# Performance work log

Measured on AMD Instinct MI355X. Metric: run time of the kernel, lower is better.

Reference implementation:

```python
"""Hybrid decoder trunk: parallel head groups (Hymba-style) of a chunked gated-DeltaNet linear attention
and a causal multi-scale pooling mixer sharing one combined input projection and one output projection,
followed by a gated MLP with a causal depthwise convolution (ConvFFN), pre-RMSNorm, plain residual adds
and one final RMSNorm.

Inputs:  x (BATCH, SEQ, D_MODEL) float32, per-layer parameters stacked over a leading DEPTH axis.
Output:  (BATCH, SEQ, D_MODEL).
"""
import math
import jax, jax.numpy as jnp
from jax import lax

D_MODEL = 2048
BATCH = 4
SEQ = 2048
DEPTH = 1

MIX_WIDTH = D_MODEL
DN_WIDTH = MIX_WIDTH // 2
DN_HEAD_DIM = 128
DN_HEADS = DN_WIDTH // DN_HEAD_DIM
POOL_WIDTH = MIX_WIDTH - DN_WIDTH
POOL_WINDOWS = (2, 4, 8, 16)
POOL_GROUPS = len(POOL_WINDOWS)
POOL_GROUP_DIM = POOL_WIDTH // POOL_GROUPS
SHORT_CONV = 4
CHUNK = 64
D_FF = 5632
FFN_CONV = 3
EPS = 1e-6
IN_WIDTH = 4 * DN_WIDTH + 2 * DN_HEADS + POOL_WIDTH


def rms_norm(x, w):
    xf = x.astype(jnp.float32)
    y = xf * lax.rsqrt(jnp.mean(xf * xf, axis=-1, keepdims=True) + EPS)
    return (y * w.astype(jnp.float32)).astype(x.dtype)


def l2norm(x):
    return x * lax.rsqrt(jnp.sum(x * x, axis=-1, keepdims=True) + EPS)


def causal_dwconv(x, w, b=None):
    K = w.shape[0]
    S = x.shape[1]
    xp = jnp.pad(x, ((0, 0), (K - 1, 0), (0, 0)))
    y = w[0] * xp[:, :S]
    for j in range(1, K):
        y = y + w[j] * xp[:, j:j + S]
    if b is not None:
        y = y + b
    return y


def chunk_gated_delta_rule(q, k, v, beta, g):
    """Gated delta rule S_t = exp(g_t)(I - b_t k_t k_t^T) S_{t-1} + b_t k_t v_t^T, o_t = S_t^T q_t.
    q,k (B,H,S,dk) l2-normalised, v (B,H,S,dv), beta,g (B,H,S); all float32. Returns (B,H,S,dv)."""
    B, H, S, dk = q.shape
    dv = v.shape[-1]
    n = S // CHUNK
    q = q * (dk ** -0.5)
    rs = lambda t: t.reshape(B, H, n, CHUNK, *t.shape[3:])
    q, k, v, beta, g = rs(q), rs(k), rs(v), rs(beta), rs(g)
    g = jnp.cumsum(g, axis=-1)
    k_beta = k * beta[..., None]
    v_beta = v * beta[..., None]
    idx = jnp.arange(CHUNK)
    causal = idx[:, None] >= idx[None, :]
    strict = idx[:, None] > idx[None, :]
    decay = jnp.exp(jnp.where(causal, g[..., :, None] - g[..., None, :], -jnp.inf))
    L = jnp.where(strict, jnp.einsum('bhncd,bhnmd->bhncm', k_beta, k) * decay, 0.0)
    eye = jnp.eye(CHUNK, dtype=q.dtype)
    rhs = jnp.concatenate([v_beta, k_beta * jnp.exp(g)[..., None]], axis=-1)
    sol = lax.linalg.triangular_solve(L + eye, rhs, left_side=True, lower=True, unit_diagonal=True)
    value, k_cum = sol[..., :dv], sol[..., dv:]
    qk = jnp.einsum('bhncd,bhnmd->bhncm', q, k) * decay
    q_g = q * jnp.exp(g)[..., None]
    k_tail = k * jnp.exp(g[..., -1:] - g)[..., None]
    g_last = jnp.exp(g[..., -1])
    xs = tuple(jnp.moveaxis(t, 2, 0) for t in (qk, q_g, k_tail, value, k_cum, g_last))

    def step(state, inp):
        qk_c, qg_c, kt_c, v_c, kc_c, gl_c = inp
        v_new = v_c - jnp.einsum('bhcd,bhde->bhce', kc_c, state)
        o = jnp.einsum('bhcd,bhde->bhce', qg_c, state) + jnp.einsum('bhcm,bhme->bhce', qk_c, v_new)
        state = state * gl_c[..., None, None] + jnp.einsum('bhcd,bhce->bhde', kt_c, v_new)
        return state, o

    state0 = jnp.zeros((B, H, dk, dv), dtype=q.dtype)
    _, o = lax.scan(step, state0, xs)
    return jnp.moveaxis(o, 0, 2).reshape(B, H, S, dv)


def multiscale_pool(u, pool_w, pool_scale):
    """Causal PoolFormer token mixer: per channel group, trailing-window mean (window 2/4/8/16,
    cumulative-sum form, count excludes padding) minus the token, per-group linear map, per-channel scale."""
    B, S, _ = u.shape
    uf = u.astype(jnp.float32).reshape(B, S, POOL_GROUPS, POOL_GROUP_DIM)
    csum = jnp.cumsum(uf, axis=1)
    pos = jnp.arange(1, S + 1, dtype=jnp.float32)[None, :, None]
    pooled = []
    for gi, w in enumerate(POOL_WINDOWS):
        c = csum[:, :, gi]
        prev = jnp.pad(c, ((0, 0), (w, 0), (0, 0)))[:, :S]
        pooled.append((c - prev) / jnp.minimum(pos, float(w)) - uf[:, :, gi])
    d = jnp.stack(pooled, axis=2)
    y = jnp.einsum('bsgc,gcd->bsgd', d, pool_w.astype(jnp.float32)).reshape(B, S, POOL_WIDTH)
    return (y * pool_scale.astype(jnp.float32)).astype(u.dtype)


def hybrid_layer(x, norm1_w, w_in, conv_qkv_w, a_log, dt_bias, out_norm_w, pool_w, pool_scale,
                 w_out, norm2_w, w_up, conv_ffn_w, conv_ffn_b, w_down):
    B, S, _ = x.shape
    f32 = jnp.float32
    h = rms_norm(x, norm1_w)
    proj = h @ w_in
    cuts = [3 * DN_WIDTH, 4 * DN_WIDTH, 4 * DN_WIDTH + DN_HEADS, 4 * DN_WIDTH + 2 * DN_HEADS]
    qkv, z, beta_logit, a_logit, u = jnp.split(proj, cuts, axis=-1)
    qkv = jax.nn.silu(causal_dwconv(qkv, conv_qkv_w))
    q, k, v = jnp.split(qkv, 3, axis=-1)
    to_heads = lambda t: t.reshape(B, S, DN_HEADS, DN_HEAD_DIM).transpose(0, 2, 1, 3).astype(f32)
    q = l2norm(to_heads(q))
    k = l2norm(to_heads(k))
    v = to_heads(v)
    beta = jax.nn.sigmoid(beta_logit.astype(f32)).transpose(0, 2, 1)
    g = (-jnp.exp(a_log.astype(f32)) *
         jax.nn.softplus(a_logit.astype(f32) + dt_bias.astype(f32))).transpose(0, 2, 1)
    o = chunk_gated_delta_rule(q, k, v, beta, g).transpose(0, 2, 1, 3)
    o = rms_norm(o, out_norm_w) * jax.nn.silu(z.reshape(B, S, DN_HEADS, DN_HEAD_DIM).astype(f32))
    o_dn = o.reshape(B, S, DN_WIDTH).astype(x.dtype)
    o_pool = multiscale_pool(u, pool_w, pool_scale)
    x = x + jnp.concatenate([o_dn, o_pool], axis=-1) @ w_out
    h = rms_norm(x, norm2_w)
    up = causal_dwconv(h @ w_up, conv_ffn_w, conv_ffn_b)
    gate, val = jnp.split(up, 2, axis=-1)
    x = x + (jax.nn.silu(gate) * val) @ w_down
    return x


def setup_inputs(seed: int = 0) -> dict:
    key = jax.random.key(seed)
    ks = jax.random.split(key, 17)
    nrm = lambda k, shape, s: jax.random.normal(k, shape, dtype=jnp.float32) * s
    L = DEPTH
    dt = jnp.exp(jax.random.uniform(ks[5], (L, DN_HEADS), minval=math.log(1e-3), maxval=math.log(0.1)))
    return {
        "x": nrm(ks[0], (BATCH, SEQ, D_MODEL), 1.0),
        "norm1_w": 1.0 + nrm(ks[1], (L, D_MODEL), 0.02),
        "w_in": nrm(ks[2], (L, D_MODEL, IN_WIDTH), D_MODEL ** -0.5),
        "conv_qkv_w": nrm(ks[3], (L, SHORT_CONV, 3 * DN_WIDTH), SHORT_CONV ** -0.5),
        "a_log": jnp.log(jax.random.uniform(ks[4], (L, DN_HEADS), minval=1.0, maxval=16.0)),
        "dt_bias": dt + jnp.log(-jnp.expm1(-dt)),
        "out_norm_w": 1.0 + nrm(ks[6], (L, DN_HEAD_DIM), 0.02),
        "pool_w": nrm(ks[7], (L, POOL_GROUPS, POOL_GROUP_DIM, POOL_GROUP_DIM), POOL_GROUP_DIM ** -0.5),
        "pool_scale": 1.0 + nrm(ks[8], (L, POOL_WIDTH), 0.02),
        "w_out": nrm(ks[9], (L, MIX_WIDTH, D_MODEL), MIX_WIDTH ** -0.5),
        "norm2_w": 1.0 + nrm(ks[10], (L, D_MODEL), 0.02),
        "w_up": nrm(ks[11], (L, D_MODEL, 2 * D_FF), D_MODEL ** -0.5),
        "conv_ffn_w": nrm(ks[12], (L, FFN_CONV, 2 * D_FF), FFN_CONV ** -0.5),
        "conv_ffn_b": nrm(ks[13], (L, 2 * D_FF), 0.01),
        "w_down": nrm(ks[14], (L, D_FF, D_MODEL), D_FF ** -0.5),
        "final_norm_w": 1.0 + nrm(ks[15], (D_MODEL,), 0.02),
    }


def reference(x, norm1_w, w_in, conv_qkv_w, a_log, dt_bias, out_norm_w, pool_w, pool_scale,
              w_out, norm2_w, w_up, conv_ffn_w, conv_ffn_b, w_down, final_norm_w):
    for l in range(DEPTH):
        x = hybrid_layer(x, norm1_w[l], w_in[l], conv_qkv_w[l], a_log[l], dt_bias[l], out_norm_w[l],
                         pool_w[l], pool_scale[l], w_out[l], norm2_w[l], w_up[l], conv_ffn_w[l],
                         conv_ffn_b[l], w_down[l])
    return rms_norm(x, final_norm_w)
```

## Files before the change

kernel.hip:

```cpp
#include <hip/hip_runtime.h>
#include <hip/hip_cooperative_groups.h>
#include <cstdio>
#include <cstdint>
namespace cg = cooperative_groups;

#ifndef ONE_LAUNCH
#define ONE_LAUNCH 1
#endif

#ifndef PLIST
#define PLIST 0,1,2,3,4,5,6,7,8
#endif
#define LAS __attribute__((address_space(3)))
typedef unsigned short bf16_t;
typedef short bf16x8 __attribute__((ext_vector_type(8)));
typedef float f32x4 __attribute__((ext_vector_type(4)));
typedef float f32x2 __attribute__((ext_vector_type(2)));
typedef float f32x16 __attribute__((ext_vector_type(16)));
typedef unsigned u32x4 __attribute__((ext_vector_type(4)));
typedef unsigned u32x2 __attribute__((ext_vector_type(2)));
typedef __bf16 bf16x2_t __attribute__((ext_vector_type(2)));

__device__ __forceinline__ unsigned pk2(float lo, float hi) { f32x2 v = {lo, hi}; bf16x2_t r = __builtin_convertvector(v, bf16x2_t); return __builtin_bit_cast(unsigned, r); }
__device__ __forceinline__ float bflo(unsigned w) { return __uint_as_float(w << 16); }
// ... 199 lines not shown
#undef PG8_LDB
#undef PG8_MMA
#undef PG8_WAIT_V
#undef PG8_WAIT_L
#undef PG8_BAR
#undef PG8_SCHED
}
}

struct EpiProj {
    static constexpr bool PERM = true;
    bf16_t* P; float* logits; const float* rstd;
    __device__ __forceinline__ void operator()(const f32x4 (&acc)[2][2][4][2], const pg8::Unit& u, int wr, int wc, int fr, int fq) const {
        const int row0 = u.pm * 256 + wr * 64 + fr;
        if (u.pn < 20) {
            const int col0 = u.pn * 256 + wc * 32 + 8 * fq;
#pragma unroll
            for (int ai = 0; ai < 2; ++ai)
#pragma unroll
                for (int m = 0; m < 4; ++m) { const int row = row0 + ai * 128 + m * 16; const float rs = rstd[row]; bf16_t* rowp = P + (size_t)row * NPROJ + col0;
#pragma unroll
                    for (int bj = 0; bj < 2; ++bj) { const f32x4 v0 = acc[ai][bj][m][0] * rs, v1 = acc[ai][bj][m][1] * rs;
                        u32x4 w; w.x = pk2(v0[0], v0[1]); w.y = pk2(v0[2], v0[3]); w.z = pk2(v1[0], v1[1]); w.w = pk2(v1[2], v1[3]);
                        *(u32x4*)(rowp + bj * 128) = w; } }
        } else if (wc == 0 && fq < 2) {
#pragma unroll
            for (int ai = 0; ai < 2; ++ai)
#pragma unroll
                for (int m = 0; m < 4; ++m) { const int row = row0 + ai * 128 + m * 16; const float rs = rstd[row]; float* lp = logits + (size_t)row * 16 + 8 * fq;
                    *(f32x4*)lp = acc[ai][0][m][0] * rs; *(f32x4*)(lp + 4) = acc[ai][0][m][1] * rs; }
        }
    }
};
struct EpiBf {
    static constexpr bool PERM = true;
    bf16_t* O; int ldc; int colbase; const float* ssq;
    __device__ __forceinline__ void operator()(const f32x4 (&acc)[2][2][4][2], const pg8::Unit& u, int wr, int wc, int fr, int fq) const {
        const int row0 = u.pm * 256 + wr * 64 + fr; const int col0 = colbase + u.pn * 256 + wc * 32 + 8 * fq;
#pragma unroll
        for (int ai = 0; ai < 2; ++ai)
#pragma unroll
            for (int m = 0; m < 4; ++m) { const int row = row0 + ai * 128 + m * 16; const float rs = ssq ? rsqrtf(ssq[row] * (1.0f / DM) + EPS) : 1.0f; bf16_t* rowp = O + (size_t)row * ldc + col0;
#pragma unroll
                for (int bj = 0; bj < 2; ++bj) { const f32x4 v0 = acc[ai][bj][m][0] * rs, v1 = acc[ai][bj][m][1] * rs;
                    u32x4 w; w.x = pk2(v0[0], v0[1]); w.y = pk2(v0[2], v0[3]); w.z = pk2(v1[0], v1[1]); w.w = pk2(v1[2], v1[3]);
                    *(u32x4*)(rowp + bj * 128) = w; } }
    }
};
struct EpiRes {
    static constexpr bool PERM = false;
    const float* base; float* out; bf16_t* ob; float* ssq;
    __device__ __forceinline__ void operator()(const f32x4 (&acc)[2][2][4][2], const pg8::Unit& u, int wr, int wc, int fr, int fq) const {
        const int row0 = u.pm * 256 + wr * 64 + fr, col0 = u.pn * 256 + wc * 32 + 4 * fq;
#pragma unroll
        for (int ai = 0; ai < 2; ++ai)
#pragma unroll
            for (int m = 0; m < 4; ++m) { const int row = row0 + ai * 128 + m * 16; const size_t off = (size_t)row * DM + col0; float ss = 0.f;
#pragma unroll
                for (int bj = 0; bj < 2; ++bj)
#pragma unroll
                    for (int n = 0; n < 2; ++n) { const f32x4 b = *(const f32x4*)(base + off + bj * 128 + n * 16); const f32x4 v = b + acc[ai][bj][m][n];
                        *(f32x4*)(out + off + bj * 128 + n * 16) = v; ss += (v[0] * v[0] + v[1] * v[1]) + (v[2] * v[2] + v[3] * v[3]);
                        if (ob) { u32x2 w; w.x = pk2(v[0], v[1]); w.y = pk2(v[2], v[3]); *(u32x2*)(ob + off + bj * 128 + n * 16) = w; } }
                ss += __shfl_xor(ss, 16); ss += __shfl_xor(ss, 32);
                if (fq == 0) atomicAdd(ssq + row, ss);
                asm volatile("" ::: "memory"); }
    }
};

struct Params { const float* in[16]; float* out; unsigned char* ws; int ph_lo, ph_hi; };
enum { I_X = 0, I_N1W, I_WIN, I_CONVQ, I_ALOG, I_DTB, I_ONW, I_POOLW, I_POOLS, I_WOUT, I_N2W, I_WUP, I_CONVF, I_CONVFB, I_WDOWN, I_FNW };

__device__ __forceinline__ void tr_item(const float* W, int ldw, int col0, int nvalid, bf16_t* WT, int ldk, int row0, int k0, const float* kscale, const float* nscale, LAS float* scr, int lane) {
    const int n = lane & 31;
#pragma unroll 8
    for (int i = 0; i < 32; ++i) { const int kk = 2 * i + (lane >> 5); float v = (n < nvalid) ? W[(size_t)(k0 + kk) * ldw + col0 + n] : 0.f; if (kscale) v *= kscale[k0 + kk]; scr[kk * 33 + n] = v; }
    asm volatile("s_waitcnt lgkmcnt(0)" ::: "memory");
    const int c = lane & 7;
#pragma unroll
    for (int j = 0; j < 4; ++j) { const int nn = (lane >> 3) + 8 * j; const LAS float* s = scr + (8 * c) * 33 + nn; const float sc = nscale ? nscale[nn] : 1.0f;
        u32x4 o; o.x = pk2(s[0 * 33] * sc, s[1 * 33] * sc); o.y = pk2(s[2 * 33] * sc, s[3 * 33] * sc); o.z = pk2(s[4 * 33] * sc, s[5 * 33] * sc); o.w = pk2(s[6 * 33] * sc, s[7 * 33] * sc);
        *(u32x4*)(WT + (size_t)(row0 + nn) * ldk + k0 + 8 * c) = o; }
    asm volatile("s_waitcnt lgkmcnt(0)" ::: "memory");
}

__device__ __forceinline__ void tr64_item(const float* W, int ldw, int col0, bf16_t* WT, int ldk, int row0, int k0, const float* kscale, const float* nscale, LAS float* scr, int lane) {
    f32x4 v[16];
    const int l15 = lane & 15, lq = lane >> 4;
#pragma unroll
    for (int i = 0; i < 16; ++i) v[i] = *(const f32x4*)(W + (size_t)(k0 + 4 * i + lq) * ldw + col0 + 4 * l15);
    if (kscale) {
#pragma unroll
        for (int i = 0; i < 16; ++i) v[i] = v[i] * kscale[k0 + 4 * i + lq];
    }
#pragma unroll
    for (int i = 0; i < 16; ++i) { LAS float* d = scr + (4 * i + lq) * 65 + 4 * l15; d[0] = v[i][0]; d[1] = v[i][1]; d[2] = v[i][2]; d[3] = v[i][3]; }
    asm volatile("s_waitcnt lgkmcnt(0)" ::: "memory");
    const int c = lane & 7;
#pragma unroll
    for (int j = 0; j < 8; ++j) { const int nn = (lane >> 3) + 8 * j; const LAS float* sp = scr + (8 * c) * 65 + nn; const float sc = nscale ? nscale[nn] : 1.0f;
        u32x4 o; o.x = pk2(sp[0 * 65] * sc, sp[1 * 65] * sc); o.y = pk2(sp[2 * 65] * sc, sp[3 * 65] * sc); o.z = pk2(sp[4 * 65] * sc, sp[5 * 65] * sc); o.w = pk2(sp[6 * 65] * sc, sp[7 * 65] * sc);
        *(u32x4*)(WT + (size_t)(row0 + nn) * ldk + k0 + 8 * c) = o; }
    asm volatile("s_waitcnt lgkmcnt(0)" ::: "memory");
}
__device__ __forceinline__ float wave_sum(float v) {
#pragma unroll
    for (int o = 1; o < 64; o <<= 1) v += __shfl_xor(v, o);
    return v;
}
__device__ __forceinline__ void phase_prep(const Params& p, LAS unsigned char* lds) {
    const int tid = threadIdx.x, lane = tid & 63, wave = tid >> 6;
    const int gw = blockIdx.x * 8 + wave, NGW = gridDim.x * 8;
    unsigned char* ws = p.ws;
    LAS float* scr = (LAS float*)(lds + wave * 16640);
    bf16_t* WinT = (bf16_t*)(ws + OFF_WIN); bf16_t* WoutT = (bf16_t*)(ws + OFF_WOUT); bf16_t* PoolT = (bf16_t*)(ws + OFF_POOLT);
    constexpr int I_A = 32 * 64, I_B = 32 * 16, I_C = 32, I_O = 32 * 32, I_P = 64;
    constexpr int NIT = I_A + I_B + I_C + I_O + I_P;
    for (int it = gw; it < NIT; it += NGW) {
        int r = it;
        if (r < I_A) { const int kb = r / 64, nb = r % 64; tr64_item(p.in[I_WIN], INW, 64 * nb, WinT, DM, 64 * nb, 64 * kb, p.in[I_N1W], nullptr, scr, lane); continue; } r -= I_A;
        if (r < I_B) { const int kb = r / 16, nb = r % 16; tr64_item(p.in[I_WIN], INW, 4112 + 64 * nb, WinT, DM, 4096 + 64 * nb, 64 * kb, p.in[I_N1W], nullptr, scr, lane); continue; } r -= I_B;
        if (r < I_C) { tr_item(p.in[I_WIN], INW, 4096, 16, WinT, DM, 5120, 64 * r, p.in[I_N1W], nullptr, scr, lane); continue; } r -= I_C;
        if (r < I_O) { const int kb = r / 32, nb = r % 32; tr64_item(p.in[I_WOUT], DM, 64 * nb, WoutT, DM, 64 * nb, 64 * kb, nullptr, nullptr, scr, lane); continue; } r -= I_O;
        { const int g = r / 16, kb = (r % 16) / 4, nb = r % 4; tr64_item(p.in[I_POOLW] + (size_t)g * 65536, 256, 64 * nb, PoolT + (size_t)g * 65536, 256, 64 * nb, 64 * kb, nullptr, p.in[I_POOLS] + g * 256 + 64 * nb, scr, lane); }
    }
    { u32x4* z = (u32x4*)(WinT + (size_t)5152 * DM); const int nz = (N1 - 5152) * DM / 8;
      for (int i = blockIdx.x * 512 + tid; i < nz; i += gridDim.x * 512) z[i] = (u32x4){0u, 0u, 0u, 0u}; }
    { float* z = (float*)(ws + OFF_SSQ2); for (int i = blockIdx.x * 512 + tid; i < 2 * MTOK; i += gridDim.x * 512) z[i] = 0.f; }
    bf16_t* XB = (bf16_t*)(ws + OFF_XB); float* rstd1 = (float*)(ws + OFF_RSTD1);
    for (int m = gw; m < MTOK; m += NGW) {
        const f32x4* xr = (const f32x4*)(p.in[I_X] + (size_t)m * DM) + lane; f32x4 v[8]; float s = 0.f;
#pragma unroll
        for (int j = 0; j < 8; ++j) { v[j] = xr[64 * j]; s += (v[j][0] * v[j][0] + v[j][1] * v[j][1]) + (v[j][2] * v[j][2] + v[j][3] * v[j][3]); }
        s = wave_sum(s);
        if (lane == 0) rstd1[m] = rsqrtf(s * (1.0f / DM) + EPS);
        u32x2* o = (u32x2*)(XB + (size_t)m * DM) + lane;
#pragma unroll
        for (int j = 0; j < 8; ++j) { u32x2 w; w.x = pk2(v[j][0], v[j][1]); w.y = pk2(v[j][2], v[j][3]); o[64 * j] = w; }
    }
}


__device__ __forceinline__ void phase_prep2(const Params& p, LAS unsigned char* lds, int vw, int nvw) {
    const int lane = threadIdx.x & 63, wave = threadIdx.x >> 6;
    LAS float* scr = (LAS float*)(lds + wave * 16640);
    bf16_t* WupT = (bf16_t*)(p.ws + OFF_WUP); bf16_t* WdownT = (bf16_t*)(p.ws + OFF_WDOWN);
    constexpr int I_U = 32 * 176, I_D = 88 * 32;
    for (int it = vw; it < I_U + I_D; it += nvw) {
        if (it < I_U) { const int kb = it / 176, nb = it % 176; tr64_item(p.in[I_WUP], NUP, 64 * nb, WupT, DM, 64 * nb, 64 * kb, p.in[I_N2W], nullptr, scr, lane); }
        else { const int r = it - I_U, kb = r / 32, nb = r % 32; tr64_item(p.in[I_WDOWN], DM, 64 * nb, WdownT, DFF, 64 * nb, 64 * kb, nullptr, nullptr, scr, lane); }
    }
}

constexpr int CP_Q = 0, CP_K = 33792, CP_V = 67584, CP_L = 101376, CP_MISC = 118784;
__device__ __forceinline__ void chunk_prep(const Params& p, LAS unsigned char* lds, int item) {
    const int tid = threadIdx.x, lane = tid & 63, wave = tid >> 6;
    const int b = item >> 8, h = (item >> 5) & 7, n = item & 31;
    const int t0 = b * SEQ + n * CH, tl0 = n * CH;
    unsigned char* ws = p.ws;
    const bf16_t* proj = (const bf16_t*)(ws + OFF_PROJ);
    const float* logits = (const float*)(ws + OFF_LOGIT);
    unsigned char* cb = ws + OFF_CHUNK + (size_t)item * CHUNK_BYTES;
    float* value_o = (float*)cb; bf16_t* kcum_o = (bf16_t*)(cb + 32768); bf16_t* qg_o = (bf16_t*)(cb + 49152); bf16_t* ktT_o = (bf16_t*)(cb + 65536); bf16_t* qk_o = (bf16_t*)(cb + 81920);
    LAS float* qS = (LAS float*)(lds + CP_Q); LAS float* kS = (LAS float*)(lds + CP_K); LAS float* vS = (LAS float*)(lds + CP_V); LAS float* Ls = (LAS float*)(lds + CP_L);
    LAS float* betaS = (LAS float*)(lds + CP_MISC); LAS float* gcS = betaS + 64; LAS float* sclk = betaS + 128; LAS float* egS = betaS + 192; LAS float* etS = betaS + 256;
    const float* cw = p.in[I_CONVQ];
    for (int it = tid; it < 3072; it += 512) {
        const int mat = it >> 10, r = (it & 1023) >> 4, c = (it & 15) * 8;
        const int col = mat * 1024 + h * HD + c;
        float a[8];
#pragma unroll
        for (int e = 0; e < 8; ++e) a[e] = 0.f;
#pragma unroll
        for (int j = 0; j < 4; ++j) {
            if (tl0 + r - 3 + j >= 0) {
                const u32x4 raw = *(const u32x4*)(proj + (size_t)(t0 + r - 3 + j) * NPROJ + col);
                const f32x4 w0 = *(const f32x4*)(cw + j * 3072 + col), w1 = *(const f32x4*)(cw + j * 3072 + col + 4);
                a[0] += w0[0] * bflo(raw.x); a[1] += w0[1] * bfhi(raw.x); a[2] += w0[2] * bflo(raw.y); a[3] += w0[3] * bfhi(raw.y);
                a[4] += w1[0] * bflo(raw.z); a[5] += w1[1] * bfhi(raw.z); a[6] += w1[2] * bflo(raw.w); a[7] += w1[3] * bfhi(raw.w);
            }
        }
        LAS float* dst = (mat == 0 ? qS : (mat == 1 ? kS : vS)) + r * 132 + c;
        *(LAS f32x4*)dst = (f32x4){silu_f(a[0]), silu_f(a[1]), silu_f(a[2]), silu_f(a[3])};
        *(LAS f32x4*)(dst + 4) = (f32x4){silu_f(a[4]), silu_f(a[5]), silu_f(a[6]), silu_f(a[7])};
    }
    __syncthreads();
    {
        const int row = tid >> 2, part = tid & 3;
        LAS float* base = (row < 64 ? qS + row * 132 : kS + (row - 64) * 132) + part * 32;
        f32x4 v[8]; float ss = 0.f;
#pragma unroll
        for (int e = 0; e < 8; ++e) { v[e] = *(LAS f32x4*)(base + 4 * e); ss += (v[e][0] * v[e][0] + v[e][1] * v[e][1]) + (v[e][2] * v[e][2] + v[e][3] * v[e][3]); }
        ss += __shfl_xor(ss, 1); ss += __shfl_xor(ss, 2);
        const float sc = rsqrtf(ss + EPS) * (row < 64 ? 0.08838834764831845f : 1.0f);
#pragma unroll
        for (int e = 0; e < 8; ++e) *(LAS f32x4*)(base + 4 * e) = v[e] * sc;
    }
    if (wave == 0) {
        const float lb = logits[(size_t)(t0 + lane) * 16 + h], la = logits[(size_t)(t0 + lane) * 16 + 8 + h];
        const float beta = 1.0f / (1.0f + __expf(-lb));
        const float x = la + p.in[I_DTB][h];
        const float sp = fmaxf(x, 0.f) + log1pf(__expf(-fabsf(x)));
        float g = -__expf(p.in[I_ALOG][h]) * sp;
#pragma unroll
        for (int o = 1; o < 64; o <<= 1) { const float t = __shfl_up(g, o); if (lane >= o) g += t; }
        const float gl = __shfl(g, 63);
        const float eg = __expf(g);
        betaS[lane] = beta; gcS[lane] = g; sclk[lane] = beta * eg; egS[lane] = eg; etS[lane] = __expf(gl - g);
        if (lane == 63) ((float*)(ws + OFF_GLAST))[item] = eg;
    }
    __syncthreads();
    {
        const int half = tid >> 8, t = tid & 255, ty = t >> 4, tx = t & 15;
        const LAS float* A = half ? qS : kS;
        float acc[4][4];
#pragma unroll
        for (int i = 0; i < 4; ++i)
#pragma unroll
            for (int j = 0; j < 4; ++j) acc[i][j] = 0.f;
#pragma unroll 4
        for (int d = 0; d < HD; d += 4) {
            f32x4 av[4], bv[4];
#pragma unroll
            for (int i = 0; i < 4; ++i) { av[i] = *(const LAS f32x4*)(A + (ty + 16 * i) * 132 + d); bv[i] = *(const LAS f32x4*)(kS + (tx + 16 * i) * 132 + d); }
#pragma unroll
            for (int i = 0; i < 4; ++i)
#pragma unroll
                for (int j = 0; j < 4; ++j) acc[i][j] += (av[i][0] * bv[j][0] + av[i][1] * bv[j][1]) + (av[i][2] * bv[j][2] + av[i][3] * bv[j][3]);
        }
#pragma unroll
        for (int i = 0; i < 4; ++i)
#pragma unroll
            for (int j = 0; j < 4; ++j) { const int ii = ty + 16 * i, jj = tx + 16 * j;
                const float dec = (ii >= jj) ? __expf(gcS[ii] - gcS[jj]) : 0.f;
                if (half == 0) Ls[ii * 68 + jj] = (ii > jj) ? betaS[ii] * acc[i][j] * dec : 0.f;
                else { const unsigned w = pk2(acc[i][j] * dec, 0.f); qk_o[ii * 64 + jj] = (bf16_t)(w & 0xffffu); } }
    }
    __syncthreads();
    if (tid < 256) {
        const int c = tid;
        unsigned msb = (c < 128) ? (unsigned)(CP_V + 4 * c) : (unsigned)(CP_K + 4 * (c - 128)), sclb = (c < 128) ? (unsigned)CP_MISC : (unsigned)(CP_MISC + 512), lsb = CP_L;
        asm volatile("" : "+v"(msb), "+v"(sclb), "+v"(lsb));
        const LAS float* Msrc = (const LAS float*)(lds + msb);
        const LAS float* scl = (const LAS float*)(lds + sclb);
        const LAS float* Lsr = (const LAS float*)(lds + lsb);
        float sol[64];
#pragma unroll
        for (int i = 0; i < 64; ++i) {
            float a = Msrc[i * 132] * scl[i];
#pragma unroll
            for (int j4 = 0; j4 < i; j4 += 4) {
                const f32x4 l = *(const LAS f32x4*)(Lsr + i * 68 + j4);
                a -= l[0] * sol[j4];
                if (j4 + 1 < i) a -= l[1] * sol[j4 + 1];
                if (j4 + 2 < i) a -= l[2] * sol[j4 + 2];
                if (j4 + 3 < i) a -= l[3] * sol[j4 + 3];
            }
            sol[i] = a;
            if (c < 128) value_o[i * 128 + c] = a;
            else { const unsigned w = pk2(-a, 0.f); kcum_o[i * 128 + (c - 128)] = (bf16_t)(w & 0xffffu); }
        }
    } else {
        const int t = tid - 256;
        for (int it = t; it < 1024; it += 256) { const int i = it >> 4, c = (it & 15) * 8; const float e = egS[i];
            const f32x4 a = *(const LAS f32x4*)(qS + i * 132 + c) * e, bq = *(const LAS f32x4*)(qS + i * 132 + c + 4) * e;
            u32x4 w; w.x = pk2(a[0], a[1]); w.y = pk2(a[2], a[3]); w.z = pk2(bq[0], bq[1]); w.w = pk2(bq[2], bq[3]);
            *(u32x4*)(qg_o + i * 128 + c) = w; }
        for (int it = t; it < 1024; it += 256) { const int d = it & 127, i0 = (it >> 7) * 8; float v[8];
#pragma unroll
            for (int e = 0; e < 8; ++e) v[e] = kS[(i0 + e) * 132 + d] * etS[i0 + e];
            u32x4 w; w.x = pk2(v[0], v[1]); w.y = pk2(v[2], v[3]); w.z = pk2(v[4], v[5]); w.w = pk2(v[6], v[7]);
            *(u32x4*)(ktT_o + d * 64 + i0) = w; }
    }
    __syncthreads();
}
__device__ __forceinline__ void pool_diff(const Params& p) {
    unsigned char* ws = p.ws;
    const bf16_t* proj = (const bf16_t*)(ws + OFF_PROJ); bf16_t* dp = (bf16_t*)(ws + OFF_DPOOL);
    for (int it = blockIdx.x * 512 + threadIdx.x; it < MTOK * 128; it += gridDim.x * 512) {
        const int t = it >> 7, c = (it & 127) * 8, g = c >> 8, w = 2 << g, tl = t & (SEQ - 1);
        const int cnt = (tl + 1 < w) ? tl + 1 : w;
        const bf16_t* src = proj + (size_t)t * NPROJ + 4096 + c;
        float s[8], u0[8];
        { const u32x4 raw = *(const u32x4*)src; u0[0] = bflo(raw.x); u0[1] = bfhi(raw.x); u0[2] = bflo(raw.y); u0[3] = bfhi(raw.y); u0[4] = bflo(raw.z); u0[5] = bfhi(raw.z); u0[6] = bflo(raw.w); u0[7] = bfhi(raw.w); }
#pragma unroll
        for (int e = 0; e < 8; ++e) s[e] = u0[e];
        for (int j = 1; j < cnt; ++j) { const u32x4 raw = *(const u32x4*)(src - (size_t)j * NPROJ);
            s[0] += bflo(raw.x); s[1] += bfhi(raw.x); s[2] += bflo(raw.y); s[3] += bfhi(raw.y); s[4] += bflo(raw.z); s[5] += bfhi(raw.z); s[6] += bflo(raw.w); s[7] += bfhi(raw.w); }
        const float inv = 1.0f / (float)cnt;
        u32x4 o; o.x = pk2(s[0] * inv - u0[0], s[1] * inv - u0[1]); o.y = pk2(s[2] * inv - u0[2], s[3] * inv - u0[3]); o.z = pk2(s[4] * inv - u0[4], s[5] * inv - u0[5]); o.w = pk2(s[6] * inv - u0[6], s[7] * inv - u0[7]);
        *(u32x4*)(dp + (size_t)t * 1024 + c) = o;
    }
}

constexpr int SC_KC = 0, SC_QG = 16896, SC_KT = 33792, SC_QK = 51200, SC_OT = 59904;
__device__ __forceinline__ bf16x8 packh(const f32x16& x, int s) {
    u32x4 r; r.x = pk2(x[8 * s + 0], x[8 * s + 1]); r.y = pk2(x[8 * s + 2], x[8 * s + 3]); r.z = pk2(x[8 * s + 4], x[8 * s + 5]); r.w = pk2(x[8 * s + 6], x[8 * s + 7]);
    return __builtin_bit_cast(bf16x8, r);
}
__device__ __forceinline__ bf16x8 frag_rd(const LAS unsigned char* base, int byteoff) {
    const u32x2 lo = *(const LAS u32x2*)(base + byteoff), hi = *(const LAS u32x2*)(base + byteoff + 16);
    u32x4 r; r.x = lo.x; r.y = lo.y; r.z = hi.x; r.w = hi.y; return __builtin_bit_cast(bf16x8, r);
}
#define SC_BAR() do { asm volatile("s_waitcnt lgkmcnt(0)" ::: "memory"); __builtin_amdgcn_s_barrier(); asm volatile("" ::: "memory"); } while (0)
__device__ __forceinline__ void scan_compute(const Params& p, LAS unsigned char* lds, int bh, int wave, int lane) {
    unsigned char* ws = p.ws;
    const float* glast = (const float*)(ws + OFF_GLAST) + bh * 32;
    const int r = lane & 31, hh = lane >> 5;
    const unsigned char* cb0 = ws + OFF_CHUNK + (size_t)(bh * 32) * CHUNK_BYTES;
    const int voff = (4 * hh) * 128 + 32 * wave + r;
    f32x16 S[4]; bf16x8 Sb[8]; f32x16 vn[2];
#pragma unroll
    for (int i = 0; i < 4; ++i)
#pragma unroll
        for (int e = 0; e < 16; ++e) S[i][e] = 0.f;
#pragma unroll
    for (int i = 0; i < 8; ++i) Sb[i] = (bf16x8){0, 0, 0, 0, 0, 0, 0, 0};
    {
        const float* val = (const float*)cb0 + voff;
#pragma unroll
        for (int mi = 0; mi < 2; ++mi)
#pragma unroll
            for (int i = 0; i < 16; ++i) vn[mi][i] = val[(32 * mi + (i & 3) + 8 * (i >> 2)) * 128];
    }
    SC_BAR();
    for (int n = 0; n < NCH; ++n) {
        LAS float* oT = (LAS float*)(lds + SC_OT + (n & 1) * 33792);
        f32x16 vnx[2];
        {
            const int nn = (n + 1 < NCH) ? n + 1 : n;
            const float* val = (const float*)(cb0 + (size_t)nn * CHUNK_BYTES) + voff;
#pragma unroll
            for (int mi = 0; mi < 2; ++mi)
#pragma unroll
                for (int i = 0; i < 16; ++i) vnx[mi][i] = val[(32 * mi + (i & 3) + 8 * (i >> 2)) * 128];
        }
        const float gl = glast[n];
        f32x16 o[2];
#pragma unroll
        for (int mi = 0; mi < 2; ++mi) {
#pragma unroll
            for (int e = 0; e < 16; ++e) o[mi][e] = 0.f;
#pragma unroll
            for (int ks = 0; ks < 8; ++ks) {
                const int off = (32 * mi + r) * 264 + (16 * ks + 4 * hh) * 2;
                vn[mi] = __builtin_amdgcn_mfma_f32_32x32x16_bf16(frag_rd(lds + SC_KC, off), Sb[ks], vn[mi], 0, 0, 0);
                o[mi] = __builtin_amdgcn_mfma_f32_32x32x16_bf16(frag_rd(lds + SC_QG, off), Sb[ks], o[mi], 0, 0, 0);
            }
        }
        bf16x8 vb[4];
#pragma unroll
        for (int ks = 0; ks < 4; ++ks) vb[ks] = packh(vn[ks >> 1], ks & 1);
#pragma unroll
        for (int mi = 0; mi < 2; ++mi)
#pragma unroll
            for (int ks = 0; ks < 4; ++ks)
                o[mi] = __builtin_amdgcn_mfma_f32_32x32x16_bf16(frag_rd(lds + SC_QK, (32 * mi + r) * 136 + (16 * ks + 4 * hh) * 2), vb[ks], o[mi], 0, 0, 0);
#pragma unroll
        for (int mi = 0; mi < 2; ++mi)
#pragma unroll
            for (int i = 0; i < 16; ++i) oT[(32 * mi + (i & 3) + 8 * (i >> 2) + 4 * hh) * 132 + 32 * wave + r] = o[mi][i];
#pragma unroll
        for (int mt = 0; mt < 4; ++mt) {
            S[mt] = S[mt] * gl;
#pragma unroll
            for (int ks = 0; ks < 4; ++ks)
                S[mt] = __builtin_amdgcn_mfma_f32_32x32x16_bf16(frag_rd(lds + SC_KT, (32 * mt + r) * 136 + (16 * ks + 4 * hh) * 2), vb[ks], S[mt], 0, 0, 0);
            Sb[2 * mt] = packh(S[mt], 0); Sb[2 * mt + 1] = packh(S[mt], 1);
        }
        vn[0] = vnx[0]; vn[1] = vnx[1];
        SC_BAR();
        SC_BAR();
    }
}
__device__ __forceinline__ void scan_finalize(const LAS float* oP, const u32x4 (&zr)[4], const float (&onw)[32], bf16_t* mp) {
    f32x4 v[8]; float ss = 0.f;
#pragma unroll
    for (int e = 0; e < 8; ++e) { v[e] = *(const LAS f32x4*)(oP + 4 * e); ss += (v[e][0] * v[e][0] + v[e][1] * v[e][1]) + (v[e][2] * v[e][2] + v[e][3] * v[e][3]); }
    ss += __shfl_xor(ss, 1); ss += __shfl_xor(ss, 2);
    const float rs = rsqrtf(ss * (1.0f / HD) + EPS);
#pragma unroll
    for (int q = 0; q < 4; ++q) {
        const f32x4 a = v[2 * q] * rs, c2 = v[2 * q + 1] * rs; const u32x4 z = zr[q];
        u32x4 w;
        w.x = pk2(a[0] * onw[8 * q + 0] * silu_f(bflo(z.x)), a[1] * onw[8 * q + 1] * silu_f(bfhi(z.x)));
        w.y = pk2(a[2] * onw[8 * q + 2] * silu_f(bflo(z.y)), a[3] * onw[8 * q + 3] * silu_f(bfhi(z.y)));
        w.z = pk2(c2[0] * onw[8 * q + 4] * silu_f(bflo(z.z)), c2[1] * onw[8 * q + 5] * silu_f(bfhi(z.z)));
        w.w = pk2(c2[2] * onw[8 * q + 6] * silu_f(bflo(z.w)), c2[3] * onw[8 * q + 7] * silu_f(bfhi(z.w)));
        *(u32x4*)(mp + 8 * q) = w;
    }
}
__device__ __forceinline__ void scan_loader(const Params& p, LAS unsigned char* lds, int bh, int lt) {
    unsigned char* ws = p.ws;
    const int b = bh >> 3, h = bh & 7;
    const bf16_t* proj = (const bf16_t*)(ws + OFF_PROJ); bf16_t* mix = (bf16_t*)(ws + OFF_MIX);
    const unsigned char* src0 = ws + OFF_CHUNK + (size_t)(bh * 32) * CHUNK_BYTES + 32768 + lt * 16;
    const int frow = lt >> 2, fpart = lt & 3;
    int sdst[14];
#pragma unroll
    for (int i = 0; i < 14; ++i) {
        int q = lt + 256 * i;
        if (i < 4) sdst[i] = SC_KC + (q >> 4) * 264 + (q & 15) * 16;
        else if (i < 8) { q -= 1024; sdst[i] = SC_QG + (q >> 4) * 264 + (q & 15) * 16; }
        else if (i < 12) { q -= 2048; sdst[i] = SC_KT + (q >> 3) * 136 + (q & 7) * 16; }
        else { q -= 3072; sdst[i] = SC_QK + (q >> 3) * 136 + (q & 7) * 16; }
    }
    float onw[32];
#pragma unroll
    for (int e = 0; e < 32; ++e) onw[e] = p.in[I_ONW][32 * fpart + e];
    u32x4 stg[14];
#pragma unroll
    for (int i = 0; i < 14; ++i) stg[i] = *(const u32x4*)(src0 + i * 4096);
#pragma unroll
    for (int i = 0; i < 14; ++i) { *(LAS u32x2*)(lds + sdst[i]) = (u32x2){stg[i].x, stg[i].y}; *(LAS u32x2*)(lds + sdst[i] + 8) = (u32x2){stg[i].z, stg[i].w}; }
    SC_BAR();
    const bf16_t* zbase = proj + (size_t)(b * SEQ + frow) * NPROJ + 3072 + h * HD + 32 * fpart;
    bf16_t* mbase = mix + (size_t)(b * SEQ + frow) * DM + h * HD + 32 * fpart;
    for (int n = 0; n < NCH; ++n) {
        u32x4 zr[4];
// ... 187 lines not shown
```

Measured before the change: 1.223 ms.

## Use MFMA with split-bf16 for chunk KK^T/QK^T and fuse conv+l2norm

```diff
diff --git a/kernel.hip b/kernel.hip
--- a/kernel.hip
+++ b/kernel.hip
@@ -375,9 +375,10 @@
     }
 }
 
-constexpr int CP_Q = 0, CP_K = 33792, CP_V = 67584, CP_L = 101376, CP_MISC = 118784;
+constexpr int CP_K = 0, CP_V = 33792, CP_L = 67584, CP_QB = 84992, CP_KH = 102400, CP_KL = 119808, CP_MISC = 137216;
+__device__ __forceinline__ bf16x8 ld_b128(const LAS unsigned char* p) { return *(const LAS bf16x8*)p; }
 __device__ __forceinline__ void chunk_prep(const Params& p, LAS unsigned char* lds, int item) {
-    const int tid = threadIdx.x, lane = tid & 63, wave = tid >> 6;
+    const int tid = threadIdx.x, lane = tid & 63, wave = __builtin_amdgcn_readfirstlane(tid >> 6);
     const int b = item >> 8, h = (item >> 5) & 7, n = item & 31;
     const int t0 = b * SEQ + n * CH, tl0 = n * CH;
     unsigned char* ws = p.ws;
@@ -385,41 +386,10 @@
     const float* logits = (const float*)(ws + OFF_LOGIT);
     unsigned char* cb = ws + OFF_CHUNK + (size_t)item * CHUNK_BYTES;
     float* value_o = (float*)cb; bf16_t* kcum_o = (bf16_t*)(cb + 32768); bf16_t* qg_o = (bf16_t*)(cb + 49152); bf16_t* ktT_o = (bf16_t*)(cb + 65536); bf16_t* qk_o = (bf16_t*)(cb + 81920);
-    LAS float* qS = (LAS float*)(lds + CP_Q); LAS float* kS = (LAS float*)(lds + CP_K); LAS float* vS = (LAS float*)(lds + CP_V); LAS float* Ls = (LAS float*)(lds + CP_L);
+    LAS float* kS = (LAS float*)(lds + CP_K); LAS float* vS = (LAS float*)(lds + CP_V); LAS float* Ls = (LAS float*)(lds + CP_L);
     LAS float* betaS = (LAS float*)(lds + CP_MISC); LAS float* gcS = betaS + 64; LAS float* sclk = betaS + 128; LAS float* egS = betaS + 192; LAS float* etS = betaS + 256;
     const float* cw = p.in[I_CONVQ];
-    for (int it = tid; it < 3072; it += 512) {
-        const int mat = it >> 10, r = (it & 1023) >> 4, c = (it & 15) * 8;
-        const int col = mat * 1024 + h * HD + c;
-        float a[8];
-#pragma unroll
-        for (int e = 0; e < 8; ++e) a[e] = 0.f;
-#pragma unroll
-        for (int j = 0; j < 4; ++j) {
-            if (tl0 + r - 3 + j >= 0) {
-                const u32x4 raw = *(const u32x4*)(proj + (size_t)(t0 + r - 3 + j) * NPROJ + col);
-                const f32x4 w0 = *(const f32x4*)(cw + j * 3072 + col), w1 = *(const f32x4*)(cw + j * 3072 + col + 4);
-                a[0] += w0[0] * bflo(raw.x); a[1] += w0[1] * bfhi(raw.x); a[2] += w0[2] * bflo(raw.y); a[3] += w0[3] * bfhi(raw.y);
-                a[4] += w1[0] * bflo(raw.z); a[5] += w1[1] * bfhi(raw.z); a[6] += w1[2] * bflo(raw.w); a[7] += w1[3] * bfhi(raw.w);
-            }
-        }
-        LAS float* dst = (mat == 0 ? qS : (mat == 1 ? kS : vS)) + r * 132 + c;
-        *(LAS f32x4*)dst = (f32x4){silu_f(a[0]), silu_f(a[1]), silu_f(a[2]), silu_f(a[3])};
-        *(LAS f32x4*)(dst + 4) = (f32x4){silu_f(a[4]), silu_f(a[5]), silu_f(a[6]), silu_f(a[7])};
-    }
-    __syncthreads();
-    {
-        const int row = tid >> 2, part = tid & 3;
-        LAS float* base = (row < 64 ? qS + row * 132 : kS + (row - 64) * 132) + part * 32;
-        f32x4 v[8]; float ss = 0.f;
-#pragma unroll
-        for (int e = 0; e < 8; ++e) { v[e] = *(LAS f32x4*)(base + 4 * e); ss += (v[e][0] * v[e][0] + v[e][1] * v[e][1]) + (v[e][2] * v[e][2] + v[e][3] * v[e][3]); }
-        ss += __shfl_xor(ss, 1); ss += __shfl_xor(ss, 2);
-        const float sc = rsqrtf(ss + EPS) * (row < 64 ? 0.08838834764831845f : 1.0f);
-#pragma unroll
-        for (int e = 0; e < 8; ++e) *(LAS f32x4*)(base + 4 * e) = v[e] * sc;
-    }
-    if (wave == 0) {
+    if (wave == 7) {
         const float lb = logits[(size_t)(t0 + lane) * 16 + h], la = logits[(size_t)(t0 + lane) * 16 + 8 + h];
         const float beta = 1.0f / (1.0f + __expf(-lb));
         const float x = la + p.in[I_DTB][h];
@@ -432,32 +402,73 @@
         betaS[lane] = beta; gcS[lane] = g; sclk[lane] = beta * eg; egS[lane] = eg; etS[lane] = __expf(gl - g);
         if (lane == 63) ((float*)(ws + OFF_GLAST))[item] = eg;
     }
+#pragma unroll
+    for (int kk = 0; kk < 6; ++kk) {
+        const int it = tid + 512 * kk;
+        const int mat = kk >> 1, r = (it & 1023) >> 4, c = (it & 15) * 8;
+        const int col = mat * 1024 + h * HD + c;
+        float a[8];
+#pragma unroll
+        for (int e = 0; e < 8; ++e) a[e] = 0.f;
+#pragma unroll
+        for (int j = 0; j < 4; ++j) {
+            const int dt = r - 3 + j; const bool ok = (tl0 + dt >= 0);
+            const u32x4 raw = *(const u32x4*)(proj + (size_t)(t0 + (ok ? dt : 0)) * NPROJ + col);
+            const float msk = ok ? 1.0f : 0.0f;
+            const f32x4 w0 = *(const f32x4*)(cw + j * 3072 + col) * msk, w1 = *(const f32x4*)(cw + j * 3072 + col + 4) * msk;
+            a[0] += w0[0] * bflo(raw.x); a[1] += w0[1] * bfhi(raw.x); a[2] += w0[2] * bflo(raw.y); a[3] += w0[3] * bfhi(raw.y);
+            a[4] += w1[0] * bflo(raw.z); a[5] += w1[1] * bfhi(raw.z); a[6] += w1[2] * bflo(raw.w); a[7] += w1[3] * bfhi(raw.w);
+        }
+#pragma unroll
+        for (int e = 0; e < 8; ++e) a[e] = silu_f(a[e]);
+        if (mat < 2) {
+            float ss = (a[0] * a[0] + a[1] * a[1]) + (a[2] * a[2] + a[3] * a[3]) + (a[4] * a[4] + a[5] * a[5]) + (a[6] * a[6] + a[7] * a[7]);
+            ss += __shfl_xor(ss, 1); ss += __shfl_xor(ss, 2); ss += __shfl_xor(ss, 4); ss += __shfl_xor(ss, 8);
+            const float sc = rsqrtf(ss + EPS) * (mat == 0 ? 0.08838834764831845f : 1.0f);
+#pragma unroll
+            for (int e = 0; e < 8; ++e) a[e] *= sc;
+        }
+        if (mat == 0) {
+            u32x4 w; w.x = pk2(a[0], a[1]); w.y = pk2(a[2], a[3]); w.z = pk2(a[4], a[5]); w.w = pk2(a[6], a[7]);
+            *(LAS u32x4*)(lds + CP_QB + r * 272 + c * 2) = w;
+        } else if (mat == 1) {
+            *(LAS f32x4*)(kS + r * 132 + c) = (f32x4){a[0], a[1], a[2], a[3]}; *(LAS f32x4*)(kS + r * 132 + c + 4) = (f32x4){a[4], a[5], a[6], a[7]};
+            u32x4 wh; wh.x = pk2(a[0], a[1]); wh.y = pk2(a[2], a[3]); wh.z = pk2(a[4], a[5]); wh.w = pk2(a[6], a[7]);
+            u32x4 wl; wl.x = pk2(a[0] - bflo(wh.x), a[1] - bfhi(wh.x)); wl.y = pk2(a[2] - bflo(wh.y), a[3] - bfhi(wh.y)); wl.z = pk2(a[4] - bflo(wh.z), a[5] - bfhi(wh.z)); wl.w = pk2(a[6] - bflo(wh.w), a[7] - bfhi(wh.w));
+            *(LAS u32x4*)(lds + CP_KH + r * 272 + c * 2) = wh; *(LAS u32x4*)(lds + CP_KL + r * 272 + c * 2) = wl;
+        } else {
+            *(LAS f32x4*)(vS + r * 132 + c) = (f32x4){a[0], a[1], a[2], a[3]}; *(LAS f32x4*)(vS + r * 132 + c + 4) = (f32x4){a[4], a[5], a[6], a[7]};
+        }
+    }
     __syncthreads();
     {
-        const int half = tid >> 8, t = tid & 255, ty = t >> 4, tx = t & 15;
-        const LAS float* A = half ? qS : kS;
-        float acc[4][4];
-#pragma unroll
-        for (int i = 0; i < 4; ++i)
-#pragma unroll
-            for (int j = 0; j < 4; ++j) acc[i][j] = 0.f;
-#pragma unroll 4
-        for (int d = 0; d < HD; d += 4) {
-            f32x4 av[4], bv[4];
-#pragma unroll
-            for (int i = 0; i < 4; ++i) { av[i] = *(const LAS f32x4*)(A + (ty + 16 * i) * 132 + d); bv[i] = *(const LAS f32x4*)(kS + (tx + 16 * i) * 132 + d); }
-#pragma unroll
-            for (int i = 0; i < 4; ++i)
-#pragma unroll
-                for (int j = 0; j < 4; ++j) acc[i][j] += (av[i][0] * bv[j][0] + av[i][1] * bv[j][1]) + (av[i][2] * bv[j][2] + av[i][3] * bv[j][3]);
-        }
-#pragma unroll
-        for (int i = 0; i < 4; ++i)
-#pragma unroll
-            for (int j = 0; j < 4; ++j) { const int ii = ty + 16 * i, jj = tx + 16 * j;
-                const float dec = (ii >= jj) ? __expf(gcS[ii] - gcS[jj]) : 0.f;
-                if (half == 0) Ls[ii * 68 + jj] = (ii > jj) ? betaS[ii] * acc[i][j] * dec : 0.f;
-                else { const unsigned w = pk2(acc[i][j] * dec, 0.f); qk_o[ii * 64 + jj] = (bf16_t)(w & 0xffffu); } }
+        const int half = wave >> 2, ti = (wave >> 1) & 1, tj = wave & 1, r = lane & 31, hh = lane >> 5;
+        f32x16 acc;
+#pragma unroll
+        for (int e = 0; e < 16; ++e) acc[e] = 0.f;
+        if (!(ti == 0 && tj == 1)) {
+            const int offA = (32 * ti + r) * 272 + 16 * hh, offB = (32 * tj + r) * 272 + 16 * hh;
+#pragma unroll
+            for (int ks = 0; ks < 8; ++ks) {
+                const bf16x8 bh_ = ld_b128(lds + CP_KH + offB + 32 * ks);
+                if (half == 0) {
+                    const bf16x8 ah = ld_b128(lds + CP_KH + offA + 32 * ks), al = ld_b128(lds + CP_KL + offA + 32 * ks), bl = ld_b128(lds + CP_KL + offB + 32 * ks);
+                    acc = __builtin_amdgcn_mfma_f32_32x32x16_bf16(ah, bh_, acc, 0, 0, 0);
+                    acc = __builtin_amdgcn_mfma_f32_32x32x16_bf16(ah, bl, acc, 0, 0, 0);
+                    acc = __builtin_amdgcn_mfma_f32_32x32x16_bf16(al, bh_, acc, 0, 0, 0);
+                } else {
+                    acc = __builtin_amdgcn_mfma_f32_32x32x16_bf16(ld_b128(lds + CP_QB + offA + 32 * ks), bh_, acc, 0, 0, 0);
+                }
+            }
+        }
+        const int jj = 32 * tj + r; const float gj = gcS[jj];
+#pragma unroll
+        for (int i = 0; i < 16; ++i) {
+            const int ii = 32 * ti + (i & 3) + 8 * (i >> 2) + 4 * hh;
+            const float dec = (ii >= jj) ? __expf(gcS[ii] - gj) : 0.f;
+            if (half == 0) Ls[ii * 68 + jj] = (ii > jj) ? betaS[ii] * acc[i] * dec : 0.f;
+            else { const unsigned w = pk2(acc[i] * dec, 0.f); qk_o[ii * 64 + jj] = (bf16_t)(w & 0xffffu); }
+        }
     }
     __syncthreads();
     if (tid < 256) {
@@ -486,8 +497,8 @@
     } else {
         const int t = tid - 256;
         for (int it = t; it < 1024; it += 256) { const int i = it >> 4, c = (it & 15) * 8; const float e = egS[i];
-            const f32x4 a = *(const LAS f32x4*)(qS + i * 132 + c) * e, bq = *(const LAS f32x4*)(qS + i * 132 + c + 4) * e;
-            u32x4 w; w.x = pk2(a[0], a[1]); w.y = pk2(a[2], a[3]); w.z = pk2(bq[0], bq[1]); w.w = pk2(bq[2], bq[3]);
+            const u32x4 q = *(const LAS u32x4*)(lds + CP_QB + i * 272 + c * 2);
+            u32x4 w; w.x = pk2(bflo(q.x) * e, bfhi(q.x) * e); w.y = pk2(bflo(q.y) * e, bfhi(q.y) * e); w.z = pk2(bflo(q.z) * e, bfhi(q.z) * e); w.w = pk2(bflo(q.w) * e, bfhi(q.w) * e);
             *(u32x4*)(qg_o + i * 128 + c) = w; }
         for (int it = t; it < 1024; it += 256) { const int d = it & 127, i0 = (it >> 7) * 8; float v[8];
 #pragma unroll
```

Result: faster. 1.170 ms (-4.3%).
